# Performance work log

Measured on AMD Instinct MI355X. Metric: run time of the kernel, lower is better.

## Reference

```python
import jax, jax.numpy as jnp
from jax import lax

D_MODEL = 2048
BATCH = 1
SEQ = 16384
DEPTH = 1

HEAD_DIM = 128
ROPE_THETA = 10000.0
Q_BLOCK = 128
LN_EPS = 1e-5
DEEPNORM_ALPHA = (2 * DEPTH) ** 0.25
DEEPNORM_BETA = (8 * DEPTH) ** -0.25
FFN_HIDDEN = 256 * ((8 * D_MODEL // 3 + 255) // 256)

NSA_HEADS = 8
NSA_KV_GROUPS = 2
NSA_HPG = NSA_HEADS // NSA_KV_GROUPS
CMP_BLOCK = 32
CMP_STRIDE = 16
CMP_HIDDEN = 2 * HEAD_DIM
SEL_BLOCK = 64
SEL_TOPK = 16
WIN = 512

DIL_PATTERNS = ((128, 1), (512, 4), (2048, 16))
N_DIL = len(DIL_PATTERNS)
DIL_HPG = 4
DIL_HEADS = N_DIL * DIL_HPG

NSA_Q_W = NSA_HEADS * HEAD_DIM
NSA_KV_W = NSA_KV_GROUPS * HEAD_DIM
NSA_GATE_W = NSA_HEADS * 3
DIL_W = DIL_HEADS * HEAD_DIM
IN_SIZES = (NSA_Q_W, NSA_KV_W, NSA_KV_W, NSA_KV_W, NSA_KV_W, NSA_KV_W, NSA_KV_W, NSA_GATE_W,
            DIL_W, DIL_W, DIL_W, D_MODEL, D_MODEL)
IN_WIDTH = sum(IN_SIZES)
BRANCH_A_W = NSA_HEADS * HEAD_DIM
BRANCH_B_W = DIL_HPG * HEAD_DIM


def _layer_norm(x, g, b):
    xf = x.astype(jnp.float32)
    mu = jnp.mean(xf, -1, keepdims=True)
    var = jnp.mean(jnp.square(xf - mu), -1, keepdims=True)
    y = (xf - mu) * lax.rsqrt(var + LN_EPS) * g.astype(jnp.float32) + b.astype(jnp.float32)
    return y.astype(x.dtype)


def _swiglu(x, w_gate, w_up, w_down):
    return (jax.nn.silu(x @ w_gate) * (x @ w_up)) @ w_down


def _rope(x):
    s = x.shape[-2]
    inv = ROPE_THETA ** (-jnp.arange(0, HEAD_DIM, 2, dtype=jnp.float32) / HEAD_DIM)
    ang = jnp.arange(s, dtype=jnp.float32)[:, None] * inv[None, :]
    cos, sin = jnp.cos(ang), jnp.sin(ang)
    x1, x2 = jnp.split(x.astype(jnp.float32), 2, axis=-1)
    return jnp.concatenate([x1 * cos - x2 * sin, x2 * cos + x1 * sin], -1).astype(x.dtype)


def _masked_softmax(s, mask):
    s = jnp.where(mask, s, -jnp.inf)
    m = jnp.max(s, -1, keepdims=True)
    m = jnp.where(jnp.isfinite(m), m, 0.0)
    e = jnp.exp(s - m)
    d = jnp.sum(e, -1, keepdims=True)
    return e / jnp.where(d > 0, d, 1.0)


def _compress(t, pos, w1, w2):
    s = t.shape[2]
    n_cmp = (s - CMP_BLOCK) // CMP_STRIDE + 1
    idx = jnp.arange(n_cmp)[:, None] * CMP_STRIDE + jnp.arange(CMP_BLOCK)[None, :]
    blk = t[:, :, idx] + pos.astype(t.dtype)
    blk = blk.reshape(blk.shape[:3] + (CMP_BLOCK * HEAD_DIM,))
    return jax.nn.gelu(blk @ w1) @ w2


def _nsa(q, k_cmp, v_cmp, k_slc, v_slc, k_win, v_win, gate_logits,
         ck_pos, ck_w1, ck_w2, cv_pos, cv_w1, cv_w2):
    b, _, s, _ = q.shape
    G, HPG, dh = NSA_KV_GROUPS, NSA_HPG, HEAD_DIM
    scale = dh ** -0.5
    q_plain = q.reshape(b, G, HPG, s, dh)
    q_rot = _rope(q).reshape(b, G, HPG, s, dh)
    kc = _compress(k_cmp, ck_pos, ck_w1, ck_w2)
    vc = _compress(v_cmp, cv_pos, cv_w1, cv_w2)
    n_cmp = kc.shape[2]
    n_sel = s // SEL_BLOCK
    top = min(SEL_TOPK, n_sel)
    cmp_end = jnp.arange(n_cmp) * CMP_STRIDE + CMP_BLOCK - 1
    c0 = jnp.arange(n_cmp) * CMP_STRIDE
    s0 = jnp.arange(n_sel) * SEL_BLOCK
    overlap = jnp.clip(jnp.minimum(c0[:, None] + CMP_BLOCK, s0[None, :] + SEL_BLOCK)
                       - jnp.maximum(c0[:, None], s0[None, :]), 0)
    cmp_to_sel = overlap.astype(jnp.float32) / CMP_STRIDE
    ks = _rope(k_slc).reshape(b, G, n_sel, SEL_BLOCK, dh)
    vs = v_slc.reshape(b, G, n_sel, SEL_BLOCK, dh)
    pad = ((0, 0), (0, 0), (WIN, 0), (0, 0))
    kw = jnp.pad(_rope(k_win), pad)
    vw = jnp.pad(v_win, pad)
    gates = jax.nn.sigmoid(gate_logits.astype(jnp.float32)).reshape(b, s, G, HPG, 3).transpose(0, 2, 3, 1, 4)
    bi = jnp.arange(b)[:, None, None, None]
    gi = jnp.arange(G)[None, :, None, None]
    blk_id = jnp.arange(n_sel)

    def block(i):
        start = i * Q_BLOCK
        t = start + jnp.arange(Q_BLOCK)
        qc = lax.dynamic_slice_in_dim(q_plain, start, Q_BLOCK, axis=3)
        qr = lax.dynamic_slice_in_dim(q_rot, start, Q_BLOCK, axis=3)
        sc = jnp.einsum('bghqd,bgnd->bghqn', qc, kc).astype(jnp.float32) * scale
        pc = _masked_softmax(sc, cmp_end[None, :] <= t[:, None])
        o_cmp = jnp.einsum('bghqn,bgnd->bghqd', pc.astype(vc.dtype), vc)
        imp = jnp.einsum('bghqn,nj->bgqj', pc, cmp_to_sel)
        cur = t // SEL_BLOCK
        valid = blk_id[None, :] <= cur[:, None]
        forced = (blk_id[None, :] == 0) | (blk_id[None, :] == cur[:, None]) | (blk_id[None, :] == cur[:, None] - 1)
        imp = jnp.where(valid, jnp.where(forced, jnp.inf, imp), -jnp.inf)
        _, top_idx = lax.top_k(imp, top)
        k_sel = ks[bi, gi, top_idx].reshape(b, G, Q_BLOCK, top * SEL_BLOCK, dh)
        v_sel = vs[bi, gi, top_idx].reshape(b, G, Q_BLOCK, top * SEL_BLOCK, dh)
        kpos = (top_idx[..., None] * SEL_BLOCK + jnp.arange(SEL_BLOCK)).reshape(b, G, Q_BLOCK, top * SEL_BLOCK)
        sel_mask = kpos <= t[:, None]
        ssl = jnp.einsum('bghqd,bgqkd->bghqk', qr, k_sel).astype(jnp.float32) * scale
        ps = _masked_softmax(ssl, sel_mask[:, :, None])
        o_slc = jnp.einsum('bghqk,bgqkd->bghqd', ps.astype(v_sel.dtype), v_sel)
        kwb = lax.dynamic_slice_in_dim(kw, start, Q_BLOCK + WIN, axis=2)
        vwb = lax.dynamic_slice_in_dim(vw, start, Q_BLOCK + WIN, axis=2)
        wpos = start - WIN + jnp.arange(Q_BLOCK + WIN)
        wmask = (wpos[None, :] >= 0) & (wpos[None, :] <= t[:, None]) & (wpos[None, :] > t[:, None] - WIN)
        sw = jnp.einsum('bghqd,bgkd->bghqk', qr, kwb).astype(jnp.float32) * scale
        pw = _masked_softmax(sw, wmask)
        o_win = jnp.einsum('bghqk,bgkd->bghqd', pw.astype(vwb.dtype), vwb)
        g = lax.dynamic_slice_in_dim(gates, start, Q_BLOCK, axis=3)
        o = g[..., 0:1] * o_cmp + g[..., 1:2] * o_slc + g[..., 2:3] * o_win
        return o.astype(q.dtype)

    out = lax.map(block, jnp.arange(s // Q_BLOCK))
    return out.transpose(1, 0, 4, 2, 3, 5).reshape(b, s, NSA_HEADS * dh)


def _dilated(q, k, v):
    b, _, s, dh = q.shape
    scale = dh ** -0.5
    qg = q.reshape(b, N_DIL, DIL_HPG, s, dh)
    kg = k.reshape(b, N_DIL, DIL_HPG, s, dh)
    vg = v.reshape(b, N_DIL, DIL_HPG, s, dh)

    def block(i):
        start = i * Q_BLOCK
        t = start + jnp.arange(Q_BLOCK)
        qb = lax.dynamic_slice_in_dim(qg, start, Q_BLOCK, axis=3)
        outs, lses = [], []
        for gidx, (win, dil) in enumerate(DIL_PATTERNS):
            n_keys = win // dil + 1
            kpos = t[:, None] - dil * jnp.arange(n_keys)[None, :]
            idx = jnp.maximum(kpos, 0)
            kk = kg[:, gidx][:, :, idx]
            vv = vg[:, gidx][:, :, idx]
            sc = jnp.einsum('bhqd,bhqkd->bhqk', qb[:, gidx], kk).astype(jnp.float32) * scale
            sc = jnp.where(kpos >= 0, sc, -jnp.inf)
            lse = jax.nn.logsumexp(sc, axis=-1)
            p = jnp.exp(sc - lse[..., None])
            outs.append(jnp.einsum('bhqk,bhqkd->bhqd', p.astype(vv.dtype), vv).astype(jnp.float32))
            lses.append(lse)
        w = jax.nn.softmax(jnp.stack(lses), axis=0)
        o = jnp.sum(w[..., None] * jnp.stack(outs), axis=0)
        return o.astype(q.dtype)

    out = lax.map(block, jnp.arange(s // Q_BLOCK))
    return out.transpose(1, 0, 3, 2, 4).reshape(b, s, DIL_HPG * dh)


def _mixer(h, w_in, ck_pos, ck_w1, ck_w2, cv_pos, cv_w1, cv_w2, w_branch_a, w_branch_b, w_o):
    b, s, _ = h.shape
    proj = h @ w_in
    points, acc = [], 0
    for size in IN_SIZES[:-1]:
        acc += size
        points.append(acc)
    (q_a, kc, vc, ksl, vsl, kwn, vwn, g_nsa, q_b, k_b, v_b, g_a, g_b) = jnp.split(proj, points, axis=-1)

    def heads(t, n):
        return t.reshape(b, s, n, HEAD_DIM).transpose(0, 2, 1, 3)

    y_a = _nsa(heads(q_a, NSA_HEADS), heads(kc, NSA_KV_GROUPS), heads(vc, NSA_KV_GROUPS),
               heads(ksl, NSA_KV_GROUPS), heads(vsl, NSA_KV_GROUPS), heads(kwn, NSA_KV_GROUPS),
               heads(vwn, NSA_KV_GROUPS), g_nsa, ck_pos, ck_w1, ck_w2, cv_pos, cv_w1, cv_w2) @ w_branch_a
    y_b = _dilated(_rope(heads(q_b, DIL_HEADS)), _rope(heads(k_b, DIL_HEADS)), heads(v_b, DIL_HEADS)) @ w_branch_b
    merged = jax.nn.sigmoid(g_a) * y_a + jax.nn.sigmoid(g_b) * y_b
    return merged @ w_o


def setup_inputs(seed: int = 0) -> dict:
    key = jax.random.key(seed)
    ks = jax.random.split(key, 26)
    L = DEPTH

    def nrm(k, shape, scale):
        return jax.random.normal(k, shape, jnp.float32) * scale

    def gain(k):
        return 1.0 + nrm(k, (L, D_MODEL), 0.02)

    return {
        "x": nrm(ks[0], (BATCH, SEQ, D_MODEL), 1.0),
        "ffn1_w_gate": nrm(ks[1], (L, D_MODEL, FFN_HIDDEN), D_MODEL ** -0.5),
        "ffn1_w_up": nrm(ks[2], (L, D_MODEL, FFN_HIDDEN), D_MODEL ** -0.5),
        "ffn1_w_down": nrm(ks[3], (L, FFN_HIDDEN, D_MODEL), DEEPNORM_BETA * FFN_HIDDEN ** -0.5),
        "ln_ffn1_g": gain(ks[4]),
        "ln_ffn1_b": nrm(ks[5], (L, D_MODEL), 0.02),
        "w_in": nrm(ks[6], (L, D_MODEL, IN_WIDTH), D_MODEL ** -0.5),
        "cmp_k_pos": nrm(ks[7], (L, CMP_BLOCK, HEAD_DIM), 0.1),
        "cmp_k_w1": nrm(ks[8], (L, CMP_BLOCK * HEAD_DIM, CMP_HIDDEN), (CMP_BLOCK * HEAD_DIM) ** -0.5),
        "cmp_k_w2": nrm(ks[9], (L, CMP_HIDDEN, HEAD_DIM), CMP_HIDDEN ** -0.5),
        "cmp_v_pos": nrm(ks[10], (L, CMP_BLOCK, HEAD_DIM), 0.1),
        "cmp_v_w1": nrm(ks[11], (L, CMP_BLOCK * HEAD_DIM, CMP_HIDDEN), (CMP_BLOCK * HEAD_DIM) ** -0.5),
        "cmp_v_w2": nrm(ks[12], (L, CMP_HIDDEN, HEAD_DIM), CMP_HIDDEN ** -0.5),
        "w_branch_a": nrm(ks[13], (L, BRANCH_A_W, D_MODEL), BRANCH_A_W ** -0.5),
        "w_branch_b": nrm(ks[14], (L, BRANCH_B_W, D_MODEL), BRANCH_B_W ** -0.5),
        "w_o": nrm(ks[15], (L, D_MODEL, D_MODEL), DEEPNORM_BETA * D_MODEL ** -0.5),
        "ln_mix_g": gain(ks[16]),
        "ln_mix_b": nrm(ks[17], (L, D_MODEL), 0.02),
        "ffn2_w_gate": nrm(ks[18], (L, D_MODEL, FFN_HIDDEN), D_MODEL ** -0.5),
        "ffn2_w_up": nrm(ks[19], (L, D_MODEL, FFN_HIDDEN), D_MODEL ** -0.5),
        "ffn2_w_down": nrm(ks[20], (L, FFN_HIDDEN, D_MODEL), DEEPNORM_BETA * FFN_HIDDEN ** -0.5),
        "ln_ffn2_g": gain(ks[21]),
        "ln_ffn2_b": nrm(ks[22], (L, D_MODEL), 0.02),
    }
# ... rest of the reference not shown
```

## Files before the change

### kernel.hip

```cpp
#include <hip/hip_runtime.h>
#include <hip/hip_cooperative_groups.h>
#include <cstdio>
#include <cstdint>
#include <cmath>
namespace cg = cooperative_groups;

#define LAS __attribute__((address_space(3)))
typedef unsigned short bf16_t;
typedef short bf16x8 __attribute__((ext_vector_type(8)));
typedef short s16x4 __attribute__((ext_vector_type(4)));
typedef float f32x4 __attribute__((ext_vector_type(4)));
typedef float f32x2 __attribute__((ext_vector_type(2)));
typedef unsigned u32x4 __attribute__((ext_vector_type(4)));
typedef unsigned u32x2 __attribute__((ext_vector_type(2)));

constexpr int S = 16384, DM = 2048, FF = 5632, NGU = 2 * FF, NWIN = 11520, WIN_SRC = 11288, PLD = 3072, NOLD = 1536;
constexpr float ALPHA = 1.189207115002721f;
constexpr float LN_EPS = 1e-5f;
constexpr float SL2 = 0.08838834764831845f * 1.4426950408889634f;
constexpr int PC_QA = 0, PC_KC = 1024, PC_VC = 1280, PC_QB = 1536;
constexpr size_t MiB = 1u << 20;
constexpr size_t WS_WAB = 1 * MiB, WS_WO = 13 * MiB, WS_CW1K = 21 * MiB, WS_CW1V = 23 * MiB, WS_CW2K = 25 * MiB, WS_CW2V = 25 * MiB + 65536, WS_CBIAS = 25 * MiB + 131072;
constexpr size_t WS_KC = 26 * MiB, WS_VC = 26 * MiB + 524288, WS_GN = 27 * MiB, WS_ST1 = 28 * MiB, WS_ST2 = 28 * MiB + 131072;
constexpr size_t WS_HF = 32 * MiB, WS_HB = 160 * MiB, WS_BIG = 224 * MiB;
// ... 319 lines not shown
                    const int row = row0 + ai * 128 + m * 16, col = col0 + bj * 128;
                    const u32x4 gv = *(const u32x4*)(sg + (size_t)row * 4096 + col);
                    u32x4 pv = (u32x4){0u, 0u, 0u, 0u}; if (!FIRST) pv = *(const u32x4*)(O + (size_t)row * DM + col);
                    f32x4 v[2];
#pragma unroll
                    for (int n = 0; n < 2; ++n) {
                        const unsigned g0 = n ? gv.z : gv.x, g1 = n ? gv.w : gv.y, p0 = n ? pv.z : pv.x, p1 = n ? pv.w : pv.y;
                        const f32x4 y = acc[ai][bj][m][n];
                        v[n][0] = bflo(p0) + bflo(g0) * y[0]; v[n][1] = bfhi(p0) + bfhi(g0) * y[1];
                        v[n][2] = bflo(p1) + bflo(g1) * y[2]; v[n][3] = bfhi(p1) + bfhi(g1) * y[3];
                    }
                    *(u32x4*)(O + (size_t)row * DM + col) = pack8(v[0], v[1]);
                }
    }
};

template <bool FRAG = false>
__device__ __forceinline__ void tr_item(const float* W, int ldw, int k0, int scol0, int nvalid, bf16_t* WT, int ldt, int drow0, int dk0, LAS float* scr, int lane) {
    const int c = lane & 31;
    float v[32];
#pragma unroll
    for (int i = 0; i < 32; ++i) { const int kk = 2 * i + (lane >> 5); v[i] = (c < nvalid) ? W[(size_t)(k0 + kk) * ldw + scol0 + c] : 0.f; }
#pragma unroll
    for (int i = 0; i < 32; ++i) { const int kk = 2 * i + (lane >> 5); scr[kk * 33 + c] = v[i]; }
    asm volatile("s_waitcnt lgkmcnt(0)" ::: "memory");
    const int c8 = lane & 7;
#pragma unroll
    for (int j = 0; j < 4; ++j) { const int n = (lane >> 3) + 8 * j; const LAS float* s = scr + (8 * c8) * 33 + n;
        u32x4 o; o.x = cvt_pk_bf16(s[0 * 33], s[1 * 33]); o.y = cvt_pk_bf16(s[2 * 33], s[3 * 33]); o.z = cvt_pk_bf16(s[4 * 33], s[5 * 33]); o.w = cvt_pk_bf16(s[6 * 33], s[7 * 33]);
        if (FRAG) { const int c = drow0 + n, k = dk0 + 8 * c8; *(u32x4*)(WT + ((size_t)((c >> 4) * (ldt >> 5) + (k >> 5)) * 64 + ((k >> 3) & 3) * 16 + (c & 15)) * 8) = o; }
        else *(u32x4*)(WT + (size_t)(drow0 + n) * ldt + dk0 + 8 * c8) = o; }
    asm volatile("s_waitcnt lgkmcnt(0)" ::: "memory");
}
__device__ __forceinline__ int win_src_col(int r) {
    if (r >= WIN_SRC) return -1;
    if (r >= 11264) return 2560 + (r - 11264);
    const int tile = r >> 8; int j = r & 255;
    const bool rope = (tile == 6) | (tile == 8) | (tile >= 10 && tile < 22);
    if (rope) { const int q = j >> 6, d = j & 63; j = (q & 1) * 128 + (q >> 1) * 64 + d; }
    const int c = tile * 256 + j;
    return c < 2560 ? c : c + 24;
}
__device__ __forceinline__ void conv_ffn(const float* Wg, const float* Wu, const float* Wd, bf16_t* GU, bf16_t* DN, LAS float* scr, int gw, int ngw, int lane) {
    constexpr int I_G = 32 * 176;
    for (int it = gw; it < 2 * I_G; it += ngw) { const int which = it / I_G, r = it % I_G, kb = r / 176, nb = r % 176, c0 = nb * 32;
        tr_item(which ? Wu : Wg, FF, kb * 64, c0, 32, GU, DM, 256 * (c0 >> 7) + (c0 & 127) + which * 128, kb * 64, scr, lane); }
    for (int it = gw; it < 88 * 64; it += ngw) { const int kb = it / 64, nb = it % 64; tr_item(Wd, DM, kb * 64, nb * 32, 32, DN, FF, nb * 32, kb * 64, scr, lane); }
}
__device__ __forceinline__ void ln_rows(const float* in, float* outf, bf16_t* outb, const float* g, const float* b, int gw, int ngw, int lane, float* stats = nullptr) {
    f32x4 gv[8], bv[8];
#pragma unroll
    for (int j = 0; j < 8; ++j) { gv[j] = *(const f32x4*)(g + 4 * (lane + 64 * j)); bv[j] = *(const f32x4*)(b + 4 * (lane + 64 * j)); }
    for (int row = gw; row < S; row += ngw) {
        const float* xr = in + (size_t)row * DM; f32x4 v[8]; float s = 0.f;
#pragma unroll
        for (int j = 0; j < 8; ++j) { v[j] = *(const f32x4*)(xr + 4 * (lane + 64 * j)); s += (v[j][0] + v[j][1]) + (v[j][2] + v[j][3]); }
        const float mean = wave_sum(s) * (1.f / DM); float s2 = 0.f;
#pragma unroll
        for (int j = 0; j < 8; ++j) { v[j] = v[j] - mean; s2 += (v[j][0] * v[j][0] + v[j][1] * v[j][1]) + (v[j][2] * v[j][2] + v[j][3] * v[j][3]); }
        const float rstd = 1.f / sqrtf(wave_sum(s2) * (1.f / DM) + LN_EPS);
        if (stats && lane == 0) *(f32x2*)(stats + 2 * (size_t)row) = (f32x2){mean, rstd};
#pragma unroll
        for (int j = 0; j < 8; ++j) { const f32x4 o = v[j] * rstd * gv[j] + bv[j];
            if (outf) *(f32x4*)(outf + (size_t)row * DM + 4 * (lane + 64 * j)) = o;
            if (outb) { u32x2 w; w.x = cvt_pk_bf16(o[0], o[1]); w.y = cvt_pk_bf16(o[2], o[3]); *(u32x2*)(outb + (size_t)row * DM + 4 * (lane + 64 * j)) = w; } }
    }
}

struct AState { float m, l; f32x4 o[8]; };
__device__ __forceinline__ void astate_init(AState& s) { s.m = -1e30f; s.l = 0.f;
#pragma unroll
    for (int i = 0; i < 8; ++i) s.o[i] = (f32x4){0.f, 0.f, 0.f, 0.f}; }
__device__ __forceinline__ int clampi(int v, int lo, int hi) { return v < lo ? lo : (v > hi ? hi : v); }

__device__ __forceinline__ void load_k(bf16x8 (&kf)[2][4], const bf16_t* __restrict__ Kb, int ld, int pos0, int dpos, int posmax, int l16, int kq) {
#pragma unroll
    for (int T = 0; T < 2; ++T) { const int p = clampi(pos0 + dpos * (16 * T + l16), 0, posmax); const bf16_t* kp = Kb + (size_t)p * ld + 8 * kq;
#pragma unroll
        for (int s = 0; s < 4; ++s) kf[T][s] = *(const bf16x8*)(kp + 32 * s); }
}
// ... 210 lines not shown
                sc[4 * T + r] = x; vd[4 * T + r] = v; mx = v ? fmaxf(mx, x) : mx; }
    }
    if (__builtin_amdgcn_ballot_w64(mx > st.m + 4.f) != 0ull) {
        mx = fmaxf(mx, __shfl_xor(mx, 16)); mx = fmaxf(mx, __shfl_xor(mx, 32));
        const float mn = fmaxf(st.m, mx), alpha = __builtin_amdgcn_exp2f(st.m - mn); st.m = mn; st.l *= alpha;
#pragma unroll
        for (int j = 0; j < 8; ++j) st.o[j] = st.o[j] * alpha;
    }
    f32x4 pa, pb; float ps = 0.f;
    const float mref = st.m - 4.f;
    if (NOMASK) {
#pragma unroll
        for (int j = 0; j < 4; ++j) { pa[j] = __builtin_amdgcn_exp2f(sc[j] - mref); pb[j] = __builtin_amdgcn_exp2f(sc[4 + j] - mref); }
        if (SLC) {
#pragma unroll
            for (int j = 0; j < 4; ++j) { pa[j] = act ? pa[j] : 0.f; pb[j] = act ? pb[j] : 0.f; }
        }
#pragma unroll
        for (int j = 0; j < 4; ++j) ps += pa[j] + pb[j];
    } else {
#pragma unroll
        for (int j = 0; j < 4; ++j) { pa[j] = vd[j] ? __builtin_amdgcn_exp2f(sc[j] - mref) : 0.f; pb[j] = vd[4 + j] ? __builtin_amdgcn_exp2f(sc[4 + j] - mref) : 0.f; ps += pa[j] + pb[j]; }
    }
    st.l += ps;
    const u32x2 pw = pack8_fp8(pa, pb);
    const i64_t pf = __builtin_bit_cast(i64_t, pw);
#pragma unroll
    for (int db = 0; db < 8; ++db) st.o[db] = __builtin_amdgcn_mfma_f32_16x16x32_fp8_fp8(cur.v[db], pf, st.o[db], 0, 0, 0);
}
template <bool SLC, class Desc>
__device__ __forceinline__ void attn_run_frag8(const i64_t (&qf)[4], const unsigned char* __restrict__ KF, const unsigned char* __restrict__ VF, const Desc& desc, int n,
                                               int lo_in, int hi, int qi, AState& st, int lane) {
    if (n <= 0) return;
    Frag8 fa, fb;
    int d0 = desc(0);
    load_frag8(fa, KF, VF, SLC ? (d0 & 0xfffff) : (d0 & ~(1 << 30)), lane);
#pragma unroll 1
    for (int i = 0; i < n; i += 2) {
        const int d1 = desc(i + 1 < n ? i + 1 : i);
        if (d0 & (1 << 30)) step_frag8<SLC, true>(qf, fa, fb, KF, VF, d0 & ~(1 << 30), d1 & ~(1 << 30), lo_in, hi, qi, st, lane);
        else step_frag8<SLC, false>(qf, fa, fb, KF, VF, d0, d1 & ~(1 << 30), lo_in, hi, qi, st, lane);
        if (i + 1 >= n) break;
        const int d2 = desc(i + 2 < n ? i + 2 : i + 1);
        if (d1 & (1 << 30)) step_frag8<SLC, true>(qf, fb, fa, KF, VF, d1 & ~(1 << 30), d2 & ~(1 << 30), lo_in, hi, qi, st, lane);
        else step_frag8<SLC, false>(qf, fb, fa, KF, VF, d1, d2 & ~(1 << 30), lo_in, hi, qi, st, lane);
        d0 = d2;
    }
}
__device__ __forceinline__ float quad_total(float v) { v += __shfl_xor(v, 16); v += __shfl_xor(v, 32); return v; }

__device__ __forceinline__ void dilated_unit(int unit, const bf16_t* proj, const bf16_t* kbf, bf16_t* nsaout, int lane) {
    const int l16 = lane & 15, kq = lane >> 4;
    const int hg = unit & 3, r16 = (unit >> 2) & 15, ut = unit >> 6;
    const int t0 = r16 + 256 * ut, tc = t0 + 16 * l16;
    const bf16_t* vbf = kbf + ((size_t)24 << 20);
    AState st; astate_init(st);
#pragma unroll 1
    for (int pt = 0; pt < 3; ++pt) {
        const int sh = 2 * pt, head = 4 * pt + hg;
        const bf16_t* qrow = proj + (size_t)tc * PLD + PC_QB + head * 128 + 8 * kq;
        bf16x8 qf[4];
#pragma unroll
        for (int s = 0; s < 4; ++s) qf[s] = *(const bf16x8*)(qrow + 32 * s);
        const int base = (r16 & ((1 << sh) - 1)) << (14 - sh), u0 = t0 >> sh, ui = u0 + (16 >> sh) * l16;
        const int lo = base + (ui - 128 < 0 ? 0 : ui - 128), hi = base + ui;
        const int first = (base + (u0 - 128 < 0 ? 0 : u0 - 128)) >> 5, last = (base + u0 + 15 * (16 >> sh)) >> 5;
        unsigned long long hoff = (unsigned long long)head * S * 128; asm volatile("" : "+s"(hoff));
        auto desc = [&](int i) { return 32 * (first + i); };
        attn_run_frag<0, false>(qf, kbf + hoff, vbf + hoff, desc, last - first + 1, lo, hi, 0, st, lane);
    }
    const float lt = quad_total(st.l), inv = lt > 0.f ? 1.f / lt : 0.f;
    bf16_t* op = nsaout + (size_t)tc * NOLD + 1024 + hg * 128 + 4 * kq;
#pragma unroll
    for (int db = 0; db < 8; ++db) { const f32x4 o = st.o[db] * inv; u32x2 w; w.x = cvt_pk_bf16(o[0], o[1]); w.y = cvt_pk_bf16(o[2], o[3]); *(u32x2*)(op + 16 * db) = w; }
}

__device__ __forceinline__ void compress_unit(int unit, const bf16_t* proj, const bf16_t* w1t, const bf16_t* w2t, const float* bias, bf16_t* outc, LAS unsigned char* scr, int lane) {
    const int l16 = lane & 15, kq = lane >> 4;
    const int rt = unit & 63, g = (unit >> 6) & 1, kv = unit >> 7;
    const bf16_t* raw = proj + (kv ? PC_VC : PC_KC) + 128 * g;
    const int n = 16 * rt + l16;
    f32x4 acc[16];
#pragma unroll
    for (int i = 0; i < 16; ++i) acc[i] = (f32x4){0.f, 0.f, 0.f, 0.f};
#pragma unroll 2
    for (int s = 0; s < 128; ++s) {
        const int tok = clampi(16 * n + (s >> 2), 0, S - 1);
        const bf16x8 af = *(const bf16x8*)(raw + (size_t)tok * PLD + (s & 3) * 32 + 8 * kq);
#pragma unroll
        for (int ct = 0; ct < 16; ++ct) { const bf16x8 bfr = *(const bf16x8*)(w1t + ((size_t)(ct * 128 + s) * 64 + lane) * 8);
            acc[ct] = __builtin_amdgcn_mfma_f32_16x16x32_bf16(af, bfr, acc[ct], 0, 0, 0); }
    }
#pragma unroll
    for (int ct = 0; ct < 16; ++ct) { const float bb = bias[16 * ct + l16];
#pragma unroll
        for (int r = 0; r < 4; ++r) { const float x = acc[ct][r] + bb; const float u2 = 1.5957691216f * (x + 0.044715f * x * x * x); const float gl = x * fsigmoid(u2);
            *(LAS bf16_t*)(scr + (4 * kq + r) * 528 + (16 * ct + l16) * 2) = (bf16_t)(cvt_pk_bf16(gl, 0.f) & 0xffffu); } }
    asm volatile("s_waitcnt lgkmcnt(0)" ::: "memory");
    f32x4 o2[8];
#pragma unroll
    for (int i = 0; i < 8; ++i) o2[i] = (f32x4){0.f, 0.f, 0.f, 0.f};
#pragma unroll
    for (int s = 0; s < 8; ++s) {
        const bf16x8 af = *(const LAS bf16x8*)(scr + l16 * 528 + (32 * s + 8 * kq) * 2);
#pragma unroll
        for (int dt = 0; dt < 8; ++dt) { const bf16x8 bfr = *(const bf16x8*)(w2t + (size_t)(16 * dt + l16) * 256 + 32 * s + 8 * kq);
            o2[dt] = __builtin_amdgcn_mfma_f32_16x16x32_bf16(af, bfr, o2[dt], 0, 0, 0); }
    }
    asm volatile("s_waitcnt lgkmcnt(0)" ::: "memory");
#pragma unroll
    for (int dt = 0; dt < 8; ++dt)
#pragma unroll
        for (int r = 0; r < 4; ++r) { const int nn = 16 * rt + 4 * kq + r, d = 16 * dt + l16;
            const bf16_t val = (bf16_t)(cvt_pk_bf16(o2[dt][r], 0.f) & 0xffffu);
            if (kv == 0) outc[(((size_t)g * 64 + (nn >> 4)) * 4 + (d >> 5)) * 512 + (((d >> 3) & 3) * 16 + (nn & 15)) * 8 + (d & 7)] = val;
            else { const int kp = nn & 31; outc[(((size_t)g * 32 + (nn >> 5)) * 8 + (d >> 4)) * 512 + ((((kp >> 2) & 3) * 16) + (d & 15)) * 8 + 4 * (kp >> 4) + (kp & 3)] = val; } }
}

__device__ __forceinline__ void nsa_unit(int unit, const bf16_t* proj, const bf16_t* kc, const bf16_t* vc, const bf16_t* gn, const float* cs, const float* sn,
                                         const bf16_t* kslf, const bf16_t* vslf, const bf16_t* kwnf, const bf16_t* vwnf, bf16_t* nsaout, LAS unsigned char* wl, int lane) {
    const int l16 = lane & 15, kq = lane >> 4;
    const int g = unit & 1, tb = unit >> 1, t0 = 4 * tb, qi = l16 >> 2, h = l16 & 3, tc = t0 + qi, head = 4 * g + h;
    LAS unsigned char* vbuf = wl; LAS float* imp = (LAS float*)(wl + VBUF_BYTES); LAS int* sel = (LAS int*)(wl + VBUF_BYTES + 4 * IMP_LD * 4);
    bf16x8 qf[4];
    { const bf16_t* qrow = proj + (size_t)tc * PLD + PC_QA + head * 128 + 8 * kq;
#pragma unroll
        for (int s = 0; s < 4; ++s) qf[s] = *(const bf16x8*)(qrow + 32 * s); }
    LAS u32x2* outl = (LAS u32x2*)(wl + OUT_OFF) + lane;
    for (int i = lane; i < 4 * IMP_LD; i += 64) imp[i] = 0.f;
    const int hic = (tc - 31) >> 4;
    const int nkmax = ((t0 + 3 - 31) >> 4) + 1, nsc = nkmax > 0 ? (nkmax + 31) >> 5 : 0;
    unsigned long long coff = (unsigned long long)g * 1024 * 128; asm volatile("" : "+s"(coff));
    const bf16_t* kcg = kc + coff; const bf16_t* vcg = vc + coff;
    AState st; astate_init(st);
    { auto desc = [&](int i) { return 32 * i; };
      attn_run_frag<1, false>(qf, kcg, vcg, desc, nsc, 0, hic, 0, st, lane);
      { const float lt = quad_total(st.l); st.l = lt > 0.f ? 1.f / lt : 0.f; }
      asm volatile("s_waitcnt lgkmcnt(0)" ::: "memory");
      attn_run_frag<2, false>(qf, kcg, vcg, desc, nsc, 0, hic, 0, st, lane, imp); }
    const float g0 = bf2f(gn[(size_t)tc * 32 + head * 3 + 0]);
#pragma unroll
    for (int i = 0; i < 8; ++i) { const f32x4 o = st.o[i] * g0; u32x2 w; w.x = cvt_pk_bf16(o[0], o[1]); w.y = cvt_pk_bf16(o[2], o[3]); outl[64 * i] = w; }
    asm volatile("s_waitcnt lgkmcnt(0)" ::: "memory");
#pragma unroll
    for (int s2 = 0; s2 < 2; ++s2) {
        const int d = 32 * s2 + 8 * kq; f32x4 c[2], sv[2];
        c[0] = *(const f32x4*)(cs + (size_t)tc * 64 + d); c[1] = *(const f32x4*)(cs + (size_t)tc * 64 + d + 4);
        sv[0] = *(const f32x4*)(sn + (size_t)tc * 64 + d); sv[1] = *(const f32x4*)(sn + (size_t)tc * 64 + d + 4);
        float o1[8], o2[8];
// ... 150 lines not shown
#define ST2 ((float*)(ws + WS_ST2))
#define HF ((float*)(ws + WS_HF))
#define HB ((bf16_t*)(ws + WS_HB))
#define GU ((bf16_t*)(ws + WS_GU))
#define DN ((bf16_t*)(ws + WS_DN))
#define ACT ((bf16_t*)(ws + WS_ACT))
#define PROJ ((bf16_t*)(ws + WS_PROJ))
#define KSLF ((bf16_t*)(ws + WS_KSLF))
#define KBF ((bf16_t*)(ws + WS_KBF))
#define VBF ((bf16_t*)(ws + WS_VBF))
#define VSLF ((bf16_t*)(ws + WS_VSLF))
#define KWNF ((bf16_t*)(ws + WS_KWNF))
#define VWNF ((bf16_t*)(ws + WS_VWNF))
#define RCOS ((float*)(ws + WS_ROPE))
#define RSIN ((float*)(ws + WS_ROPE) + (size_t)S * 64)
#define WINT ((bf16_t*)(ws + WS_WIN))
#define NSAOUT ((bf16_t*)(ws + WS_NSAOUT))
#define SIGG ((bf16_t*)P.out)
    pg8::StaticOrder SO;
#define CG_SYNC() do { asm volatile("s_waitcnt vmcnt(0) lgkmcnt(0)" ::: "memory"); grid.sync(); \
        if (__builtin_amdgcn_readfirstlane(threadIdx.x >> 6) == 0) { __builtin_amdgcn_fence(__ATOMIC_ACQUIRE, "agent"); asm volatile("s_waitcnt vmcnt(0)" ::: "memory"); } \
        __syncthreads(); } while (0)
    volatile LAS unsigned* xst = (volatile LAS unsigned*)(lds + 8 * WAVE_LDS);
    if (threadIdx.x < 2) xst[threadIdx.x] = 0u;
    __syncthreads();
    const XcdBarrier xbar = xcd_barrier_post((unsigned*)P.ws, xst);
    __syncthreads();
    const int vbid = (int)(xst[2] * 8u + xbar.x);
#define GRID_SYNC() do { asm volatile("s_waitcnt vmcnt(0) lgkmcnt(0)" ::: "memory"); unsigned zz_ = 0u; asm volatile("" : "+v"(zz_)); \
        xcd_barrier(xbar, wave_s * 64 + (int)__builtin_amdgcn_mbcnt_hi(~0u, __builtin_amdgcn_mbcnt_lo(~0u, zz_))); } while (0)

    { PHASE_WS;
        conv_ffn(P.in[1], P.in[2], P.in[3], GU, DN, scr, gw, ngw, lane);
        for (int it = gw; it < 32 * 360; it += ngw) { const int kb = it / 360, nb = it % 360, dr = nb * 32; const int sc = win_src_col(dr);
            tr_item(P.in[6], WIN_SRC, kb * 64, sc < 0 ? 0 : sc, sc < 0 ? 0 : (dr == 11264 ? 24 : 32), WINT, DM, dr, kb * 64, scr, lane); }
        for (int it = gw; it < 16 * 64; it += ngw) { const int kb = it / 64, nb = it % 64; tr_item(P.in[13], DM, kb * 64, nb * 32, 32, WAB, 1024, nb * 32, kb * 64, scr, lane); }
        for (int it = gw; it < 8 * 64; it += ngw) { const int kb = it / 64, nb = it % 64; tr_item(P.in[14], DM, kb * 64, nb * 32, 32, WAB + (size_t)DM * 1024, 512, nb * 32, kb * 64, scr, lane); }
        for (int it = gw; it < 32 * 64; it += ngw) { const int kb = it / 64, nb = it % 64; tr_item(P.in[15], DM, kb * 64, nb * 32, 32, WO, DM, nb * 32, kb * 64, scr, lane); }
        for (int it = gw; it < 2 * 64 * 8; it += ngw) { const int w = it / 512, r = it % 512, kb = r / 8, nb = r % 8; tr_item<true>(w ? P.in[11] : P.in[8], 256, kb * 64, nb * 32, 32, w ? CW1V : CW1K, 4096, nb * 32, kb * 64, scr, lane); }
        for (int it = gw; it < 2 * 4 * 4; it += ngw) { const int w = it / 16, r = it % 16, kb = r / 4, nb = r % 4; tr_item(w ? P.in[12] : P.in[9], 128, kb * 64, nb * 32, 32, w ? CW2V : CW2K, 256, nb * 32, kb * 64, scr, lane); }
        { const float* x = P.in[0];
            for (size_t i = gtid; i < (size_t)S * DM / 8; i += gthreads) { const f32x4 a = *(const f32x4*)(x + 8 * i), b = *(const f32x4*)(x + 8 * i + 4); *(u32x4*)(HB + 8 * i) = pack8(a, b); } }
        for (int o = gw; o < 512; o += ngw) { const int w = o >> 8, c = o & 255; const float* pos = w ? P.in[10] : P.in[7]; const float* w1 = w ? P.in[11] : P.in[8];
            float s = 0.f; for (int kk = lane; kk < 4096; kk += 64) s += pos[kk] * w1[(size_t)kk * 256 + c];
            s = wave_sum(s); if (lane == 0) CBIAS[o] = s; }
    }
    CG_SYNC();
    { PHASE_WS; pg8::Gemm g{HB, GU, S, NGU, DM, DM, DM}; SO.init(S, NGU, G, (int)blockIdx.x); EpiSwiglu E{ACT}; pg8::gemm_phase(lds, g, SO, E, tid); }
    GRID_SYNC();
    { PHASE_WS; pg8::Gemm g{ACT, DN, S, DM, FF, FF, FF}; SO.init(S, DM, G, (int)blockIdx.x); EpiResF32 E{P.in[0], HF, ALPHA, 0.5f}; pg8::gemm_phase(lds, g, SO, E, tid); }
    GRID_SYNC();
    { PHASE_WS;
        ln_rows(HF, nullptr, HB, P.in[4], P.in[5], gw, ngw, lane, ST1);
        for (size_t i = gtid; i < (size_t)S * 64; i += gthreads) { const int t = (int)(i >> 6), j = (int)(i & 63); const float ang = (float)t * P.inv_freq[j]; RCOS[i] = cosf(ang); RSIN[i] = sinf(ang); }
    }
    GRID_SYNC();
    { PHASE_WS; pg8::Gemm g{HB, WINT, S, NWIN, DM, DM, DM}; SO.init(S, NWIN, G, (int)blockIdx.x); EpiWin E{PROJ, SIGG, GN, RCOS, KSLF, KBF}; pg8::gemm_phase(lds, g, SO, E, tid); }
    GRID_SYNC();
    { PHASE_WS;
      int vb = (int)blockIdx.x;
      { bool ok = true; unsigned* cen = (unsigned*)P.ws;
#pragma unroll
        for (int j = 0; j < 8; ++j) ok &= (xb_ld(&cen[XB_XCNT(j)]) * 8u == (unsigned)G);
        if (ok) vb = vbid; }
        if (wave == 0) { for (int u = blockIdx.x; u < 256; u += G) { const int kv = u >> 7; compress_unit(u, PROJ, kv ? CW1V : CW1K, kv ? CW2V : CW2K, CBIAS + 256 * kv, kv ? VC : KC, wl, lane); } }
        else if ((G & 7) == 0) {
            const int x = vb & 7, lw = (vb >> 3) * 7 + (wave - 1), nlw = (G >> 3) * 7;
            for (int j = lw; j < 512; j += nlw) dilated_unit(64 * (x + 8 * (j >> 6)) + (j & 63), PROJ, KBF, NSAOUT, lane);
        } else { for (int u = blockIdx.x * 7 + (wave - 1); u < 4096; u += G * 7) dilated_unit(u, PROJ, KBF, NSAOUT, lane); }
    }
    GRID_SYNC();
    { PHASE_WS;
      int vb = (int)blockIdx.x;
      { bool ok = true; unsigned* cen = (unsigned*)P.ws;
#pragma unroll
        for (int j = 0; j < 8; ++j) ok &= (xb_ld(&cen[XB_XCNT(j)]) * 8u == (unsigned)G);
        if (ok) vb = vbid; }
      if ((G & 7) == 0) {
          const int bx = vb, x = bx & 7, g = x & 1, wj = ((bx >> 3) * 4 + (x >> 1)) * 8 + wave, nwj = (G >> 1) * 8;
          for (int tb = wj; tb < 4096; tb += nwj) nsa_unit(2 * tb + g, PROJ, KC, VC, GN, RCOS, RSIN, KSLF, VSLF, KWNF, VWNF, NSAOUT, wl, lane);
      } else { for (int u = gw; u < 8192; u += ngw) nsa_unit(u, PROJ, KC, VC, GN, RCOS, RSIN, KSLF, VSLF, KWNF, VWNF, NSAOUT, wl, lane); } }
    GRID_SYNC();
    { PHASE_WS; SO.init(S, DM, G, (int)blockIdx.x);
      { pg8::Gemm g{NSAOUT, WAB, S, DM, 1024, NOLD, 1024}; EpiGate<true> E{SIGG, HB}; pg8::gemm_phase(lds, g, SO, E, tid); }
      { pg8::Gemm g{NSAOUT + 1024, WAB + (size_t)DM * 1024, S, DM, 512, NOLD, 512}; EpiGate<false> E{SIGG + 2048, HB}; pg8::gemm_phase(lds, g, SO, E, tid); } }
    GRID_SYNC();
    { PHASE_WS; pg8::Gemm g{HB, WO, S, DM, DM, DM, DM}; SO.init(S, DM, G, (int)blockIdx.x); EpiResLnF32 E{HF, ST1, P.in[4], P.in[5], HF, ALPHA, 1.0f}; pg8::gemm_phase(lds, g, SO, E, tid); }
    GRID_SYNC();
    { PHASE_WS;
        ln_rows(HF, nullptr, HB, P.in[16], P.in[17], gw, ngw, lane, ST2);
        conv_ffn(P.in[18], P.in[19], P.in[20], GU, DN, scr, gw, ngw, lane);
    }
    GRID_SYNC();
    { PHASE_WS; pg8::Gemm g{HB, GU, S, NGU, DM, DM, DM}; SO.init(S, NGU, G, (int)blockIdx.x); EpiSwiglu E{ACT}; pg8::gemm_phase(lds, g, SO, E, tid); }
    GRID_SYNC();
    { PHASE_WS; pg8::Gemm g{ACT, DN, S, DM, FF, FF, FF}; SO.init(S, DM, G, (int)blockIdx.x); EpiResLnF32 E{HF, ST2, P.in[16], P.in[17], P.out, ALPHA, 0.5f}; pg8::gemm_phase(lds, g, SO, E, tid); }
    GRID_SYNC();
    { PHASE_WS; (void)ws; ln_rows(P.out, P.out, nullptr, P.in[21], P.in[22], gw, ngw, lane); }
}

extern "C" void kernel_launch(void* const* d_in, const int* in_sizes, int n_in, void* d_out, int out_size, void* d_ws, size_t ws_size, hipStream_t stream) {
    static int grid = 0;
// ... 19 lines not shown
```

Before: 4.181 ms.

## Pipeline weight transposes, deepen attention prefetch, split compression across block waves

Weight-transpose loops now go through a streaming helper that issues the global loads for the next item while the current one is written through LDS, hiding load latency. The sparse-attention fragment loop becomes a three-buffer rotation so each step prefetches two steps ahead. The compression MLP used to run on one wave per block and is now split across all eight waves, with partial sums reduced in LDS behind block barriers. All eight waves then take dilated units, and the dilated unit-to-(head, row) mapping is reordered. These changes cost extra registers and LDS, and the new block-wide barriers could stall waves in the mixed compress/dilated phase.

```diff
diff --git a/kernel.hip b/kernel.hip
--- a/kernel.hip
+++ b/kernel.hip
@@ -375,6 +375,41 @@
         else *(u32x4*)(WT + (size_t)(drow0 + n) * ldt + dk0 + 8 * c8) = o; }
     asm volatile("s_waitcnt lgkmcnt(0)" ::: "memory");
 }
+struct TrP { const float* W; int ldw, k0, scol0, nvalid; bf16_t* WT; int ldt, drow0, dk0; };
+__device__ __forceinline__ void tr_load(float (&v)[32], const TrP& q, int lane) {
+    const int c = lane & 31;
+#pragma unroll
+    for (int i = 0; i < 32; ++i) { const int kk = 2 * i + (lane >> 5); v[i] = (c < q.nvalid) ? q.W[(size_t)(q.k0 + kk) * q.ldw + q.scol0 + c] : 0.f; }
+}
+__device__ __forceinline__ void tr_store(const float (&v)[32], const TrP& q, LAS float* scr, int lane) {
+    const int c = lane & 31;
+#pragma unroll
+    for (int i = 0; i < 32; ++i) { const int kk = 2 * i + (lane >> 5); scr[kk * 33 + c] = v[i]; }
+    asm volatile("s_waitcnt lgkmcnt(0)" ::: "memory");
+    const int c8 = lane & 7;
+#pragma unroll
+    for (int j = 0; j < 4; ++j) { const int n = (lane >> 3) + 8 * j; const LAS float* s = scr + (8 * c8) * 33 + n;
+        u32x4 o; o.x = cvt_pk_bf16(s[0 * 33], s[1 * 33]); o.y = cvt_pk_bf16(s[2 * 33], s[3 * 33]); o.z = cvt_pk_bf16(s[4 * 33], s[5 * 33]); o.w = cvt_pk_bf16(s[6 * 33], s[7 * 33]);
+        *(u32x4*)(q.WT + (size_t)(q.drow0 + n) * q.ldt + q.dk0 + 8 * c8) = o; }
+    asm volatile("s_waitcnt lgkmcnt(0)" ::: "memory");
+}
+template <class F>
+__device__ __forceinline__ void tr_stream(int n, int gw, int ngw, const F& params, LAS float* scr, int lane) {
+    int it = gw; if (it >= n) return;
+    float va[32], vb[32];
+    TrP pa = params(it), pb = pa; tr_load(va, pa, lane);
+    for (;;) {
+        const int it2 = it + ngw; const bool has2 = it2 < n;
+        if (has2) { pb = params(it2); tr_load(vb, pb, lane); }
+        tr_store(va, pa, scr, lane);
+        if (!has2) break;
+        const int it3 = it2 + ngw; const bool has3 = it3 < n;
+        if (has3) { pa = params(it3); tr_load(va, pa, lane); }
+        tr_store(vb, pb, scr, lane);
+        if (!has3) break;
+        it = it3;
+    }
+}
 __device__ __forceinline__ int win_src_col(int r) {
     if (r >= WIN_SRC) return -1;
     if (r >= 11264) return 2560 + (r - 11264);
@@ -386,9 +421,9 @@
 }
 __device__ __forceinline__ void conv_ffn(const float* Wg, const float* Wu, const float* Wd, bf16_t* GU, bf16_t* DN, LAS float* scr, int gw, int ngw, int lane) {
     constexpr int I_G = 32 * 176;
-    for (int it = gw; it < 2 * I_G; it += ngw) { const int which = it / I_G, r = it % I_G, kb = r / 176, nb = r % 176, c0 = nb * 32;
-        tr_item(which ? Wu : Wg, FF, kb * 64, c0, 32, GU, DM, 256 * (c0 >> 7) + (c0 & 127) + which * 128, kb * 64, scr, lane); }
-    for (int it = gw; it < 88 * 64; it += ngw) { const int kb = it / 64, nb = it % 64; tr_item(Wd, DM, kb * 64, nb * 32, 32, DN, FF, nb * 32, kb * 64, scr, lane); }
+    tr_stream(2 * I_G, gw, ngw, [&](int it) { const int which = it / I_G, r = it % I_G, kb = r / 176, nb = r % 176, c0 = nb * 32;
+        return TrP{which ? Wu : Wg, FF, kb * 64, c0, 32, GU, DM, 256 * (c0 >> 7) + (c0 & 127) + which * 128, kb * 64}; }, scr, lane);
+    tr_stream(88 * 64, gw, ngw, [&](int it) { const int kb = it / 64, nb = it % 64; return TrP{Wd, DM, kb * 64, nb * 32, 32, DN, FF, nb * 32, kb * 64}; }, scr, lane);
 }
 __device__ __forceinline__ void ln_rows(const float* in, float* outf, bf16_t* outb, const float* g, const float* b, int gw, int ngw, int lane, float* stats = nullptr) {
     f32x4 gv[8], bv[8];
@@ -665,26 +700,33 @@
 __device__ __forceinline__ void attn_run_frag8(const i64_t (&qf)[4], const unsigned char* __restrict__ KF, const unsigned char* __restrict__ VF, const Desc& desc, int n,
                                                int lo_in, int hi, int qi, AState& st, int lane) {
     if (n <= 0) return;
-    Frag8 fa, fb;
-    int d0 = desc(0);
-    load_frag8(fa, KF, VF, SLC ? (d0 & 0xfffff) : (d0 & ~(1 << 30)), lane);
+    Frag8 fa, fb, fc;
+    constexpr int NM = ~(1 << 30);
+    int d0 = desc(0), d1 = desc(n > 1 ? 1 : 0);
+    load_frag8(fa, KF, VF, SLC ? (d0 & 0xfffff) : (d0 & NM), lane);
+    load_frag8(fb, KF, VF, SLC ? (d1 & 0xfffff) : (d1 & NM), lane);
+#define F8_STEP(CUR, NXT2, DC, DN2) do { \
+        if ((DC) & (1 << 30)) step_frag8<SLC, true>(qf, CUR, NXT2, KF, VF, (DC) & NM, (DN2) & NM, lo_in, hi, qi, st, lane); \
+        else step_frag8<SLC, false>(qf, CUR, NXT2, KF, VF, (DC), (DN2) & NM, lo_in, hi, qi, st, lane); } while (0)
 #pragma unroll 1
-    for (int i = 0; i < n; i += 2) {
-        const int d1 = desc(i + 1 < n ? i + 1 : i);
-        if (d0 & (1 << 30)) step_frag8<SLC, true>(qf, fa, fb, KF, VF, d0 & ~(1 << 30), d1 & ~(1 << 30), lo_in, hi, qi, st, lane);
-        else step_frag8<SLC, false>(qf, fa, fb, KF, VF, d0, d1 & ~(1 << 30), lo_in, hi, qi, st, lane);
+    for (int i = 0; i < n; i += 3) {
+        const int d2 = desc(i + 2 < n ? i + 2 : n - 1);
+        F8_STEP(fa, fc, d0, d2);
         if (i + 1 >= n) break;
-        const int d2 = desc(i + 2 < n ? i + 2 : i + 1);
-        if (d1 & (1 << 30)) step_frag8<SLC, true>(qf, fb, fa, KF, VF, d1 & ~(1 << 30), d2 & ~(1 << 30), lo_in, hi, qi, st, lane);
-        else step_frag8<SLC, false>(qf, fb, fa, KF, VF, d1, d2 & ~(1 << 30), lo_in, hi, qi, st, lane);
-        d0 = d2;
-    }
+        const int d3 = desc(i + 3 < n ? i + 3 : n - 1);
+        F8_STEP(fb, fa, d1, d3);
+        if (i + 2 >= n) break;
+        const int d4 = desc(i + 4 < n ? i + 4 : n - 1);
+        F8_STEP(fc, fb, d2, d4);
+        d0 = d3; d1 = d4;
+    }
+#undef F8_STEP
 }
 __device__ __forceinline__ float quad_total(float v) { v += __shfl_xor(v, 16); v += __shfl_xor(v, 32); return v; }
 
 __device__ __forceinline__ void dilated_unit(int unit, const bf16_t* proj, const bf16_t* kbf, bf16_t* nsaout, int lane) {
     const int l16 = lane & 15, kq = lane >> 4;
-    const int hg = unit & 3, r16 = (unit >> 2) & 15, ut = unit >> 6;
+    const int hg = (unit >> 4) & 3, r16 = unit & 15, ut = unit >> 6;
     const int t0 = r16 + 256 * ut, tc = t0 + 16 * l16;
     const bf16_t* vbf = kbf + ((size_t)24 << 20);
     AState st; astate_init(st);
@@ -708,7 +750,7 @@
     for (int db = 0; db < 8; ++db) { const f32x4 o = st.o[db] * inv; u32x2 w; w.x = cvt_pk_bf16(o[0], o[1]); w.y = cvt_pk_bf16(o[2], o[3]); *(u32x2*)(op + 16 * db) = w; }
 }
 
-__device__ __forceinline__ void compress_unit(int unit, const bf16_t* proj, const bf16_t* w1t, const bf16_t* w2t, const float* bias, bf16_t* outc, LAS unsigned char* scr, int lane) {
+__device__ __forceinline__ void compress_unit(int unit, const bf16_t* proj, const bf16_t* w1t, const bf16_t* w2t, const float* bias, bf16_t* outc, LAS unsigned char* lds, int wave, int lane) {
     const int l16 = lane & 15, kq = lane >> 4;
     const int rt = unit & 63, g = (unit >> 6) & 1, kv = unit >> 7;
     const bf16_t* raw = proj + (kv ? PC_VC : PC_KC) + 128 * g;
@@ -717,37 +759,42 @@
 #pragma unroll
     for (int i = 0; i < 16; ++i) acc[i] = (f32x4){0.f, 0.f, 0.f, 0.f};
 #pragma unroll 2
-    for (int s = 0; s < 128; ++s) {
+    for (int si = 0; si < 16; ++si) {
+        const int s = 16 * wave + si;
         const int tok = clampi(16 * n + (s >> 2), 0, S - 1);
         const bf16x8 af = *(const bf16x8*)(raw + (size_t)tok * PLD + (s & 3) * 32 + 8 * kq);
 #pragma unroll
         for (int ct = 0; ct < 16; ++ct) { const bf16x8 bfr = *(const bf16x8*)(w1t + ((size_t)(ct * 128 + s) * 64 + lane) * 8);
             acc[ct] = __builtin_amdgcn_mfma_f32_16x16x32_bf16(af, bfr, acc[ct], 0, 0, 0); }
     }
-#pragma unroll
-    for (int ct = 0; ct < 16; ++ct) { const float bb = bias[16 * ct + l16];
-#pragma unroll
-        for (int r = 0; r < 4; ++r) { const float x = acc[ct][r] + bb; const float u2 = 1.5957691216f * (x + 0.044715f * x * x * x); const float gl = x * fsigmoid(u2);
-            *(LAS bf16_t*)(scr + (4 * kq + r) * 528 + (16 * ct + l16) * 2) = (bf16_t)(cvt_pk_bf16(gl, 0.f) & 0xffffu); } }
-    asm volatile("s_waitcnt lgkmcnt(0)" ::: "memory");
-    f32x4 o2[8];
-#pragma unroll
-    for (int i = 0; i < 8; ++i) o2[i] = (f32x4){0.f, 0.f, 0.f, 0.f};
+    LAS f32x4* part = (LAS f32x4*)lds;
+#pragma unroll
+    for (int ct = 0; ct < 16; ++ct) part[(wave * 16 + ct) * 64 + lane] = acc[ct];
+    __syncthreads();
+    LAS unsigned char* hid = lds + 131072;
+#pragma unroll
+    for (int c2 = 0; c2 < 2; ++c2) { const int ct = 2 * wave + c2; f32x4 sum = (f32x4){0.f, 0.f, 0.f, 0.f};
+#pragma unroll
+        for (int w = 0; w < 8; ++w) sum += part[(w * 16 + ct) * 64 + lane];
+        const float bb = bias[16 * ct + l16];
+#pragma unroll
+        for (int r = 0; r < 4; ++r) { const float x = sum[r] + bb; const float u2 = 1.5957691216f * (x + 0.044715f * x * x * x); const float gl = x * fsigmoid(u2);
+            *(LAS bf16_t*)(hid + (4 * kq + r) * 528 + (16 * ct + l16) * 2) = (bf16_t)(cvt_pk_bf16(gl, 0.f) & 0xffffu); } }
+    __syncthreads();
+    f32x4 o2 = (f32x4){0.f, 0.f, 0.f, 0.f};
+    const int dt = wave;
 #pragma unroll
     for (int s = 0; s < 8; ++s) {
-        const bf16x8 af = *(const LAS bf16x8*)(scr + l16 * 528 + (32 * s + 8 * kq) * 2);
-#pragma unroll
-        for (int dt = 0; dt < 8; ++dt) { const bf16x8 bfr = *(const bf16x8*)(w2t + (size_t)(16 * dt + l16) * 256 + 32 * s + 8 * kq);
-            o2[dt] = __builtin_amdgcn_mfma_f32_16x16x32_bf16(af, bfr, o2[dt], 0, 0, 0); }
-    }
-    asm volatile("s_waitcnt lgkmcnt(0)" ::: "memory");
-#pragma unroll
-    for (int dt = 0; dt < 8; ++dt)
-#pragma unroll
-        for (int r = 0; r < 4; ++r) { const int nn = 16 * rt + 4 * kq + r, d = 16 * dt + l16;
-            const bf16_t val = (bf16_t)(cvt_pk_bf16(o2[dt][r], 0.f) & 0xffffu);
-            if (kv == 0) outc[(((size_t)g * 64 + (nn >> 4)) * 4 + (d >> 5)) * 512 + (((d >> 3) & 3) * 16 + (nn & 15)) * 8 + (d & 7)] = val;
-            else { const int kp = nn & 31; outc[(((size_t)g * 32 + (nn >> 5)) * 8 + (d >> 4)) * 512 + ((((kp >> 2) & 3) * 16) + (d & 15)) * 8 + 4 * (kp >> 4) + (kp & 3)] = val; } }
+        const bf16x8 af = *(const LAS bf16x8*)(hid + l16 * 528 + (32 * s + 8 * kq) * 2);
+        const bf16x8 bfr = *(const bf16x8*)(w2t + (size_t)(16 * dt + l16) * 256 + 32 * s + 8 * kq);
+        o2 = __builtin_amdgcn_mfma_f32_16x16x32_bf16(af, bfr, o2, 0, 0, 0);
+    }
+#pragma unroll
+    for (int r = 0; r < 4; ++r) { const int nn = 16 * rt + 4 * kq + r, d = 16 * dt + l16;
+        const bf16_t val = (bf16_t)(cvt_pk_bf16(o2[r], 0.f) & 0xffffu);
+        if (kv == 0) outc[(((size_t)g * 64 + (nn >> 4)) * 4 + (d >> 5)) * 512 + (((d >> 3) & 3) * 16 + (nn & 15)) * 8 + (d & 7)] = val;
+        else { const int kp = nn & 31; outc[(((size_t)g * 32 + (nn >> 5)) * 8 + (d >> 4)) * 512 + ((((kp >> 2) & 3) * 16) + (d & 15)) * 8 + 4 * (kp >> 4) + (kp & 3)] = val; } }
+    __syncthreads();
 }
 
 __device__ __forceinline__ void nsa_unit(int unit, const bf16_t* proj, const bf16_t* kc, const bf16_t* vc, const bf16_t* gn, const float* cs, const float* sn,
@@ -964,8 +1011,9 @@
 
     { PHASE_WS;
         conv_ffn(P.in[1], P.in[2], P.in[3], GU, DN, scr, gw, ngw, lane);
-        for (int it = gw; it < 32 * 360; it += ngw) { const int kb = it / 360, nb = it % 360, dr = nb * 32; const int sc = win_src_col(dr);
-            tr_item(P.in[6], WIN_SRC, kb * 64, sc < 0 ? 0 : sc, sc < 0 ? 0 : (dr == 11264 ? 24 : 32), WINT, DM, dr, kb * 64, scr, lane); }
+        { const float* win = P.in[6]; bf16_t* wint = WINT;
+          tr_stream(32 * 360, gw, ngw, [&](int it) { const int kb = it / 360, nb = it % 360, dr = nb * 32; const int sc = win_src_col(dr);
+              return TrP{win, WIN_SRC, kb * 64, sc < 0 ? 0 : sc, sc < 0 ? 0 : (dr == 11264 ? 24 : 32), wint, DM, dr, kb * 64}; }, scr, lane); }
         for (int it = gw; it < 16 * 64; it += ngw) { const int kb = it / 64, nb = it % 64; tr_item(P.in[13], DM, kb * 64, nb * 32, 32, WAB, 1024, nb * 32, kb * 64, scr, lane); }
         for (int it = gw; it < 8 * 64; it += ngw) { const int kb = it / 64, nb = it % 64; tr_item(P.in[14], DM, kb * 64, nb * 32, 32, WAB + (size_t)DM * 1024, 512, nb * 32, kb * 64, scr, lane); }
         for (int it = gw; it < 32 * 64; it += ngw) { const int kb = it / 64, nb = it % 64; tr_item(P.in[15], DM, kb * 64, nb * 32, 32, WO, DM, nb * 32, kb * 64, scr, lane); }
@@ -995,11 +1043,11 @@
 #pragma unroll
         for (int j = 0; j < 8; ++j) ok &= (xb_ld(&cen[XB_XCNT(j)]) * 8u == (unsigned)G);
         if (ok) vb = vbid; }
-        if (wave == 0) { for (int u = blockIdx.x; u < 256; u += G) { const int kv = u >> 7; compress_unit(u, PROJ, kv ? CW1V : CW1K, kv ? CW2V : CW2K, CBIAS + 256 * kv, kv ? VC : KC, wl, lane); } }
-        else if ((G & 7) == 0) {
-            const int x = vb & 7, lw = (vb >> 3) * 7 + (wave - 1), nlw = (G >> 3) * 7;
+        for (int u = blockIdx.x; u < 256; u += G) { const int kv = u >> 7; compress_unit(u, PROJ, kv ? CW1V : CW1K, kv ? CW2V : CW2K, CBIAS + 256 * kv, kv ? VC : KC, lds, wave, lane); }
+        if ((G & 7) == 0) {
+            const int x = vb & 7, lw = (vb >> 3) * 8 + wave, nlw = (G >> 3) * 8;
             for (int j = lw; j < 512; j += nlw) dilated_unit(64 * (x + 8 * (j >> 6)) + (j & 63), PROJ, KBF, NSAOUT, lane);
-        } else { for (int u = blockIdx.x * 7 + (wave - 1); u < 4096; u += G * 7) dilated_unit(u, PROJ, KBF, NSAOUT, lane); }
+        } else { for (int u = gw; u < 4096; u += ngw) dilated_unit(u, PROJ, KBF, NSAOUT, lane); }
     }
     GRID_SYNC();
     { PHASE_WS;
```

After: 4.128 ms. Within noise of the previous version (-1.3%).
